# Kernel tuning notes

Measured on AMD Instinct MI355X. Metric: run time of the kernel, lower is better.

Reference implementation:

```python
"""Hybrid bidirectional encoder trunk (Hymba-style parallel head groups).

Each layer:
  h   = RMSNorm_pre(x)
  p   = h @ w_in                      # single combined input projection, columns split among groups
  yc  = short gated conv mixer on p[..., :3*D_CONV]   (8 heads x 64 channels)
  yf  = Re(2-D DFT over (positions, 64 group channels)) on p[..., 3*D_CONV:]  (8 channel groups x 64)
  m   = concat(HeadRMSNorm(yc), HeadRMSNorm(yf)) @ w_out
  x   = x + RMSNorm_post(m)
  f   = relu(RMSNorm_pre2(x) @ w_up)^2 @ w_down
  x   = x + RMSNorm_post2(f)

Inputs:  x_prompt (BATCH, SEQ, D_MODEL), x_sample (DEC_BATCH, DEC_SEQ, D_MODEL), per-layer weights stacked on a leading DEPTH axis.
Outputs: (y_prompt (BATCH, SEQ, D_MODEL), y_sample (DEC_BATCH, DEC_SEQ, D_MODEL)).
"""
import jax, jax.numpy as jnp
from jax import lax

D_MODEL = 1024
BATCH = 2
SEQ = 16384
DEPTH = 4
DEC_BATCH = 8
DEC_SEQ = 8192

D_MIX = D_MODEL
HEAD_DIM = 64
D_CONV = D_MIX // 2
D_FOURIER = D_MIX - D_CONV
N_CONV_HEADS = D_CONV // HEAD_DIM
N_FOURIER_GROUPS = D_FOURIER // HEAD_DIM
CONV_WIDTH = 3
D_FF = 4 * D_MODEL
D_IN_PROJ = 3 * D_CONV + D_FOURIER
EPS = 1e-6


def rms_norm(x, g):
    xf = x.astype(jnp.float32)
    y = xf * lax.rsqrt(jnp.mean(xf * xf, axis=-1, keepdims=True) + EPS)
    return (y * g.astype(jnp.float32)).astype(x.dtype)


def head_rms_norm(u, g, n_heads):
    b, s, d = u.shape
    uf = u.astype(jnp.float32).reshape(b, s, n_heads, d // n_heads)
    uf = uf * lax.rsqrt(jnp.mean(uf * uf, axis=-1, keepdims=True) + EPS)
    return (uf.reshape(b, s, d) * g.astype(jnp.float32)).astype(u.dtype)


def short_conv_mixer(u, conv_w):
    gate_b, gate_c, v = jnp.split(u, 3, axis=-1)
    z = gate_c * v
    zp = jnp.pad(z, ((0, 0), (1, 1), (0, 0)))
    conv = zp[:, :-2] * conv_w[0] + zp[:, 1:-1] * conv_w[1] + zp[:, 2:] * conv_w[2]
    return gate_b * conv


def fourier_mixer(u):
    b, s, d = u.shape
    ug = u.astype(jnp.float32).reshape(b, s, N_FOURIER_GROUPS, HEAD_DIM)
    yg = jnp.fft.fftn(ug, axes=(1, 3), norm="ortho").real
    return yg.reshape(b, s, d).astype(u.dtype)


def encoder_layer(x, g_mix_pre, w_in, conv_w, g_conv_out, g_fourier_out, w_out,
                  g_mix_post, g_mlp_pre, w_up, w_down, g_mlp_post):
    h = rms_norm(x, g_mix_pre)
    p = jnp.einsum("bsd,de->bse", h, w_in)
    yc = short_conv_mixer(p[..., :3 * D_CONV], conv_w)
    yf = fourier_mixer(p[..., 3 * D_CONV:])
    merged = jnp.concatenate(
        [head_rms_norm(yc, g_conv_out, N_CONV_HEADS),
         head_rms_norm(yf, g_fourier_out, N_FOURIER_GROUPS)], axis=-1)
    m = jnp.einsum("bse,ed->bsd", merged, w_out)
    x = x + rms_norm(m, g_mix_post)
    h2 = rms_norm(x, g_mlp_pre)
    a = jax.nn.relu(jnp.einsum("bsd,df->bsf", h2, w_up))
    f = jnp.einsum("bsf,fd->bsd", a * a, w_down)
    return x + rms_norm(f, g_mlp_post)


def run_trunk(x, g_mix_pre, w_in, conv_w, g_conv_out, g_fourier_out, w_out,
              g_mix_post, g_mlp_pre, w_up, w_down, g_mlp_post):
    for l in range(DEPTH):
        x = encoder_layer(x, g_mix_pre[l], w_in[l], conv_w[l], g_conv_out[l],
                          g_fourier_out[l], w_out[l], g_mix_post[l], g_mlp_pre[l],
                          w_up[l], w_down[l], g_mlp_post[l])
    return x


def setup_inputs(seed: int = 0) -> dict:
    key = jax.random.key(seed)
    ks = jax.random.split(key, 13)
    f32 = jnp.float32

    def gain(k, d):
        return 1.0 + 0.05 * jax.random.normal(k, (DEPTH, d), f32)

    return {
        "x_prompt": jax.random.normal(ks[0], (BATCH, SEQ, D_MODEL), f32),
        "x_sample": jax.random.normal(ks[1], (DEC_BATCH, DEC_SEQ, D_MODEL), f32),
        "g_mix_pre": gain(ks[2], D_MODEL),
        "w_in": jax.random.normal(ks[3], (DEPTH, D_MODEL, D_IN_PROJ), f32) * D_MODEL ** -0.5,
        "conv_w": jax.random.normal(ks[4], (DEPTH, CONV_WIDTH, D_CONV), f32) * CONV_WIDTH ** -0.5,
        "g_conv_out": gain(ks[5], D_CONV),
        "g_fourier_out": gain(ks[6], D_FOURIER),
        "w_out": jax.random.normal(ks[7], (DEPTH, D_MIX, D_MODEL), f32) * D_MIX ** -0.5,
        "g_mix_post": gain(ks[8], D_MODEL),
        "g_mlp_pre": gain(ks[9], D_MODEL),
        "w_up": jax.random.normal(ks[10], (DEPTH, D_MODEL, D_FF), f32) * D_MODEL ** -0.5,
        "w_down": jax.random.normal(ks[11], (DEPTH, D_FF, D_MODEL), f32) * D_FF ** -0.5,
        "g_mlp_post": gain(ks[12], D_MODEL),
    }


def reference(x_prompt, x_sample, g_mix_pre, w_in, conv_w, g_conv_out, g_fourier_out,
              w_out, g_mix_post, g_mlp_pre, w_up, w_down, g_mlp_post):
    y_prompt = run_trunk(x_prompt, g_mix_pre, w_in, conv_w, g_conv_out, g_fourier_out,
                         w_out, g_mix_post, g_mlp_pre, w_up, w_down, g_mlp_post)
    y_sample = run_trunk(x_sample, g_mix_pre, w_in, conv_w, g_conv_out, g_fourier_out,
                         w_out, g_mix_post, g_mlp_pre, w_up, w_down, g_mlp_post)
    return (y_prompt, y_sample)
```

## Files before the change

kernel.hip:

```cpp
#include <hip/hip_runtime.h>
#include <hip/hip_cooperative_groups.h>
#include <cstdio>
namespace cg = cooperative_groups;

#define LAS __attribute__((address_space(3)))
typedef unsigned short bf16_t;
typedef short bf16x8 __attribute__((ext_vector_type(8)));
typedef float f32x4 __attribute__((ext_vector_type(4)));
typedef float f32x2 __attribute__((ext_vector_type(2)));
typedef unsigned u32x4 __attribute__((ext_vector_type(4)));
typedef unsigned u32x2 __attribute__((ext_vector_type(2)));

constexpr int D = 1024, DIN = 2048, DFF = 4096, NL = 4;
constexpr int SP = 16384, BP = 2, SS = 8192, BS = 8;
constexpr int TP = BP * SP, TS = BS * SS, T = TP + TS;
constexpr float EPS = 1e-6f;
constexpr int NCH = 2;
constexpr int TCH = T / NCH;

constexpr size_t MiB = (size_t)1 << 20;
constexpr size_t WS_W = 1 * MiB;
constexpr size_t WL_IN = 0, WL_OUT = 4 * MiB, WL_UP = 6 * MiB, WL_DN = 14 * MiB, WL_SZ = 22 * MiB;
constexpr size_t WS_H = WS_W + NL * WL_SZ;
constexpr size_t WS_R = WS_H + (size_t)T * D * 2;
constexpr size_t WS_P = WS_R;
constexpr size_t WS_INTER = WS_R + (size_t)T * DIN * 2;
constexpr size_t WS_M = WS_R;
constexpr size_t WS_A = WS_R;
constexpr size_t WS_F = WS_INTER;
constexpr size_t WS_END = WS_INTER + (size_t)T * 256 * 8;

constexpr int LDS_STAGE = 131072, LDS_MISC = LDS_STAGE, LDS_BYTES = LDS_STAGE + 4096;
constexpr int NTHREADS = 512, NWAVES = 8;

struct Params {
    const float* xp; const float* xs; const float* g_mix_pre; const float* w_in; const float* conv_w;
    const float* g_conv_out; const float* g_fourier_out; const float* w_out; const float* g_mix_post;
    const float* g_mlp_pre; const float* w_up; const float* w_down; const float* g_mlp_post;
    float* out; unsigned char* ws;
};

__device__ __forceinline__ unsigned cvt_pk_bf16(float lo, float hi) { unsigned r; asm volatile("v_cvt_pk_bf16_f32 %0, %1, %2" : "=v"(r) : "v"(lo), "v"(hi)); return r; }
__device__ __forceinline__ float bf_lo(unsigned w) { return __uint_as_float(w << 16); }
__device__ __forceinline__ float bf_hi(unsigned w) { return __uint_as_float(w & 0xffff0000u); }
__device__ __forceinline__ float wave_sum(float v) {
#pragma unroll
    for (int o = 1; o < 64; o <<= 1) v += __shfl_xor(v, o);
    return v;
}
__device__ __forceinline__ void load8(const bf16_t* ptr, float (&v)[8]) {
    const u32x4 q = *(const u32x4*)ptr;
    v[0] = bf_lo(q.x); v[1] = bf_hi(q.x); v[2] = bf_lo(q.y); v[3] = bf_hi(q.y); v[4] = bf_lo(q.z); v[5] = bf_hi(q.z); v[6] = bf_lo(q.w); v[7] = bf_hi(q.w);
}

namespace pg8 {
constexpr int BM = 256, BK = 64, HALF = 128, HTB = HALF * BK * 2, STAGE_BYTES = 8 * HTB, NXCD = 8, WGM = 8;
__device__ __forceinline__ int lds_byte(int r, int c) { const int st = (r >> 4) * 2 + (c >> 5), rr = r & 15, cc = c & 31, ob = rr * 64 + cc * 2; return st * 1024 + (ob ^ (((ob >> 9) & 1) << 5)); }
__device__ __forceinline__ void stage_rc(int b, int& R, int& C) { const int st = b / 1024, sb = b % 1024, swz = sb ^ (((sb >> 9) & 1) << 5); R = (st >> 1) * 16 + swz / 64; C = (st & 1) * 32 + (swz % 64) / 2; }
__device__ __forceinline__ int perm32(int rho) { const int n = rho >> 4, i = rho & 15; return 8 * (i >> 2) + 4 * n + (i & 3); }

struct Unit { int pm, pn; };
struct Gemm { const bf16_t* A; const bf16_t* Bt; int M, N, K; };

struct StaticOrder {
    int nM, nN, nwg, G, c;
    __device__ void init(int M, int N, int G_, int c_) { nM = M / BM; nN = N / BM; nwg = nM * nN; G = G_; c = c_; }
    __device__ bool next(int i, Unit& u) const {
        const long L = (long)i * G + c; if (L >= nwg) return false;
        int wgid = (int)L; { const int q = nwg / NXCD, r = nwg % NXCD, xcd = wgid % NXCD, off = wgid / NXCD; wgid = (xcd < r ? xcd * (q + 1) : r * (q + 1) + (xcd - r) * q) + off; }
        const int nig = WGM * nN, gid = wgid / nig, fm = gid * WGM, gsz = (nM - fm) < WGM ? (nM - fm) : WGM;
        u.pm = fm + ((wgid % nig) % gsz); u.pn = (wgid % nig) / gsz; return true;
    }
};

struct EpiBf16 {
    bf16_t* O; int ldc; int act;
    __device__ __forceinline__ void operator()(const f32x4 (&acc)[2][2][4][2], const Unit& u, int wr, int wc, int fr, int fq) const {
        const int row0 = u.pm * BM + wr * 64 + fr; const int col0 = u.pn * BM + wc * 32 + 8 * fq;
#pragma unroll
        for (int ai = 0; ai < 2; ++ai)
#pragma unroll
            for (int m = 0; m < 4; ++m) { bf16_t* rowp = O + (size_t)(row0 + ai * HALF + m * 16) * ldc + col0;
#pragma unroll
                for (int bj = 0; bj < 2; ++bj) { f32x4 v0 = acc[ai][bj][m][0], v1 = acc[ai][bj][m][1];
                    if (act) {
#pragma unroll
                        for (int j = 0; j < 4; ++j) { const float a0 = fmaxf(v0[j], 0.f), a1 = fmaxf(v1[j], 0.f); v0[j] = a0 * a0; v1[j] = a1 * a1; } }
                    u32x4 w; w.x = cvt_pk_bf16(v0[0], v0[1]); w.y = cvt_pk_bf16(v0[2], v0[3]); w.z = cvt_pk_bf16(v1[0], v1[1]); w.w = cvt_pk_bf16(v1[2], v1[3]);
                    *(u32x4*)(rowp + bj * HALF) = w; } }
    }
};

template <class Epi, class Sched>
__device__ __forceinline__ void gemm_phase(LAS unsigned char* lds, const Gemm g, const Sched& S, const Epi& E) {
    int tid_ = threadIdx.x; asm volatile("" : "+v"(tid_));
    const int tid = tid_, wid = __builtin_amdgcn_readfirstlane(tid >> 6), lane = tid & 63, wr = wid >> 2, wc = wid & 3, fr = lane & 15, fq = lane >> 4;
    const int K = g.K, nt = K / BK;
    unsigned voffA[2], voffB[2];
#pragma unroll
    for (int i = 0; i < 2; ++i) { int R, C; stage_rc(tid * 16 + i * 8192, R, C); const int Rb = (R & ~31) + perm32(R & 31);
        voffA[i] = (unsigned)(R * K + C) * 2u; voffB[i] = (unsigned)(Rb * K + C) * 2u; }
    const size_t kstep = (size_t)(BK * 2);
    const size_t hstep = (size_t)HALF * K * 2;
    const size_t tstep = 2 * hstep;
    const unsigned ldsw = (unsigned)wid * 1024u;
    const int aoff = lds_byte(wr * 64 + fr, fq * 8), boff = lds_byte(wc * 32 + fr, fq * 8);
#define PG8_SA(b, h) (((b) * 2 + (h)) * HTB)
#define PG8_SB(b, h) ((4 + (b) * 2 + (h)) * HTB)
#define PG8_STAGE(bufoff, gbase, voff) do { _Pragma("unroll") for (int _i = 0; _i < 2; ++_i) \
        __builtin_amdgcn_global_load_lds((const unsigned*)((const char*)(gbase) + (voff)[_i]), (LAS unsigned*)(lds + (bufoff) + ldsw + _i * 8192), 16, 0, 0); } while (0)
#define PG8_LDA(dst, b, h) do { _Pragma("unroll") for (int m = 0; m < 4; ++m) _Pragma("unroll") for (int k = 0; k < 2; ++k) dst[m][k] = *(const LAS bf16x8*)(lds + PG8_SA(b, h) + aoff + m * 2048 + k * 1024); } while (0)
#define PG8_LDB(dst, b, h) do { _Pragma("unroll") for (int n = 0; n < 2; ++n) _Pragma("unroll") for (int k = 0; k < 2; ++k) dst[n][k] = *(const LAS bf16x8*)(lds + PG8_SB(b, h) + boff + n * 2048 + k * 1024); } while (0)
#define PG8_MMA(ai, bj, At, Bt) do { __builtin_amdgcn_s_setprio(1); _Pragma("unroll") for (int m = 0; m < 4; ++m) _Pragma("unroll") for (int n = 0; n < 2; ++n) _Pragma("unroll") for (int k = 0; k < 2; ++k) \
        acc[ai][bj][m][n] = __builtin_amdgcn_mfma_f32_16x16x32_bf16(Bt[n][k], At[m][k], acc[ai][bj][m][n], 0, 0, 0); __builtin_amdgcn_s_setprio(0); } while (0)
#define PG8_WAIT_V(n) asm volatile("s_waitcnt vmcnt(" #n ")" ::: "memory")
#define PG8_WAIT_L(n) asm volatile("s_waitcnt lgkmcnt(" #n ")" ::: "memory")
#define PG8_BAR __builtin_amdgcn_s_barrier()
#define PG8_SCHED __builtin_amdgcn_sched_barrier(0)
    Unit cur, nxt; int ui = 0;
    if (!S.next(0, cur)) return;
    f32x4 acc[2][2][4][2];
#pragma unroll
    for (int a = 0; a < 2; ++a)
#pragma unroll
        for (int b = 0; b < 2; ++b)
#pragma unroll
            for (int m = 0; m < 4; ++m)
#pragma unroll
                for (int n = 0; n < 2; ++n) acc[a][b][m][n] = (f32x4){0.f, 0.f, 0.f, 0.f};
    bf16x8 At[4][2], B0[2][2], B1[2][2];
    const char* cA = (const char*)g.A + (size_t)cur.pm * tstep; const char* cB = (const char*)g.Bt + (size_t)cur.pn * tstep;
    PG8_STAGE(PG8_SB(0, 0), cB, voffB); PG8_STAGE(PG8_SA(0, 0), cA, voffA); PG8_STAGE(PG8_SB(0, 1), cB + hstep, voffB); PG8_STAGE(PG8_SA(0, 1), cA + hstep, voffA);
    if (wr == 1) PG8_BAR;
    PG8_WAIT_V(4); PG8_BAR;
    PG8_STAGE(PG8_SB(1, 0), cB + kstep, voffB); PG8_STAGE(PG8_SA(1, 0), cA + kstep, voffA); PG8_STAGE(PG8_SB(1, 1), cB + hstep + kstep, voffB);
    PG8_WAIT_V(6); PG8_BAR;
    for (;;) {
        const bool has_next = S.next(ui + 1, nxt);
        const char* nA = has_next ? (const char*)g.A + (size_t)nxt.pm * tstep : cA; const char* nB = has_next ? (const char*)g.Bt + (size_t)nxt.pn * tstep : cB;
        for (int t = 0; t < nt; t += 2) {
            const bool last = (t == nt - 2);
            const char* a1 = cA + (size_t)(t + 1) * kstep;
            const char* a2 = last ? nA : cA + (size_t)(t + 2) * kstep; const char* b2 = last ? nB : cB + (size_t)(t + 2) * kstep;
            const char* a3 = a2 + kstep; const char* b3 = b2 + kstep;
            PG8_LDB(B0, 0, 0); PG8_SCHED; PG8_LDA(At, 0, 0); PG8_STAGE(PG8_SA(1, 1), a1 + hstep, voffA);
            PG8_WAIT_L(8); PG8_BAR; PG8_WAIT_L(0); PG8_MMA(0, 0, At, B0); PG8_BAR; PG8_SCHED;
            PG8_LDB(B1, 0, 1); PG8_STAGE(PG8_SB(0, 0), b2, voffB);
            PG8_BAR; PG8_WAIT_L(0); PG8_MMA(0, 1, At, B1); PG8_BAR;
            PG8_LDA(At, 0, 1); PG8_STAGE(PG8_SA(0, 0), a2, voffA);
            PG8_BAR; PG8_WAIT_L(0); PG8_MMA(1, 0, At, B0); PG8_BAR; PG8_SCHED;
            PG8_STAGE(PG8_SB(0, 1), b2 + hstep, voffB);
            PG8_WAIT_V(6); PG8_BAR; PG8_MMA(1, 1, At, B1); PG8_BAR;
            PG8_LDB(B0, 1, 0); PG8_SCHED; PG8_LDA(At, 1, 0); PG8_STAGE(PG8_SA(0, 1), a2 + hstep, voffA);
            PG8_WAIT_L(8); PG8_BAR; PG8_WAIT_L(0); PG8_MMA(0, 0, At, B0); PG8_BAR; PG8_SCHED;
            PG8_LDB(B1, 1, 1); PG8_STAGE(PG8_SB(1, 0), b3, voffB);
            PG8_BAR; PG8_WAIT_L(0); PG8_MMA(0, 1, At, B1); PG8_BAR;
            PG8_LDA(At, 1, 1); PG8_STAGE(PG8_SA(1, 0), a3, voffA);
            PG8_BAR; PG8_WAIT_L(0); PG8_MMA(1, 0, At, B0); PG8_BAR; PG8_SCHED;
            PG8_STAGE(PG8_SB(1, 1), b3 + hstep, voffB);
            PG8_WAIT_V(6); PG8_BAR; PG8_MMA(1, 1, At, B1); PG8_BAR;
        }
        E(acc, cur, wr, wc, fr, fq);
        if (!has_next) break;
#pragma unroll
        for (int a = 0; a < 2; ++a)
#pragma unroll
            for (int b = 0; b < 2; ++b)
#pragma unroll
                for (int m = 0; m < 4; ++m)
#pragma unroll
                    for (int n = 0; n < 2; ++n) acc[a][b][m][n] = (f32x4){0.f, 0.f, 0.f, 0.f};
        cur = nxt; cA = nA; cB = nB; ++ui;
    }
    PG8_WAIT_V(0);
    if (wr == 0) PG8_BAR;
    PG8_BAR;
#undef PG8_SA
#undef PG8_SB
#undef PG8_STAGE
#undef PG8_LDA
#undef PG8_LDB
#undef PG8_MMA
#undef PG8_WAIT_V
#undef PG8_WAIT_L
#undef PG8_BAR
#undef PG8_SCHED
}
}

__device__ __forceinline__ void p0_transpose_item(const float* W, int K, int ldN, int nblk, bf16_t* WT, const float* gain, LAS float* scr, int item, int lane) {
    const int kb = item / nblk, nb = item % nblk, k0 = 64 * kb, n0 = 32 * nb;
#pragma unroll 8
    for (int i = 0; i < 32; ++i) { const int kk = 2 * i + (lane >> 5); const float gk = gain ? gain[k0 + kk] : 1.f;
        scr[kk * 33 + (lane & 31)] = W[(size_t)(k0 + kk) * ldN + n0 + (lane & 31)] * gk; }
    asm volatile("s_waitcnt lgkmcnt(0)" ::: "memory");
    const int c = lane & 7;
#pragma unroll
    for (int j = 0; j < 4; ++j) { const int n = (lane >> 3) + 8 * j; const LAS float* s = scr + (8 * c) * 33 + n;
        u32x4 o; o.x = cvt_pk_bf16(s[0 * 33], s[1 * 33]); o.y = cvt_pk_bf16(s[2 * 33], s[3 * 33]); o.z = cvt_pk_bf16(s[4 * 33], s[5 * 33]); o.w = cvt_pk_bf16(s[6 * 33], s[7 * 33]);
        *(u32x4*)(WT + (size_t)(n0 + n) * K + k0 + 8 * c) = o; }
    asm volatile("s_waitcnt lgkmcnt(0)" ::: "memory");
}
__device__ __forceinline__ void p0_fold_item(const float* Win  , const float* gpre, bf16_t* WT  , const LAS float* tab, int item, int lane) {
    const int kb = item >> 3, g = item & 7, k = kb * 64 + lane;
    const float gk = gpre[k] * 0.125f;
    const f32x4* src = (const f32x4*)(Win + (size_t)k * DIN + 1536 + g * 64);
    float row[64];
#pragma unroll
    for (int i = 0; i < 16; ++i) { const f32x4 v = src[i]; row[4 * i] = v.x * gk; row[4 * i + 1] = v.y * gk; row[4 * i + 2] = v.z * gk; row[4 * i + 3] = v.w * gk; }
    for (int j = 0; j < 64; ++j) {
        const int cj = (j == 0) ? 0 : (j == 1 ? 32 : (j >> 1)), off = (j >= 2 && (j & 1)) ? 16 : 0;
        float acc = 0.f;
#pragma unroll
        for (int d = 0; d < 64; ++d) acc += row[d] * tab[(cj * d + off) & 63];
        WT[(size_t)(1536 + g * 64 + j) * D + k] = (bf16_t)(cvt_pk_bf16(acc, 0.f) & 0xffffu);
    }
}
__device__ __forceinline__ void rms_row_to_bf16(const float* xrow, bf16_t* orow, int lane) {
    const f32x4* xr = (const f32x4*)xrow + lane;
    f32x4 v[4]; float s = 0.f;
#pragma unroll
    for (int j = 0; j < 4; ++j) { v[j] = xr[64 * j]; s += (v[j].x * v[j].x + v[j].y * v[j].y) + (v[j].z * v[j].z + v[j].w * v[j].w); }
    const float rstd = rsqrtf(wave_sum(s) * (1.f / D) + EPS);
    u32x2* o8 = (u32x2*)orow + lane;
#pragma unroll
    for (int j = 0; j < 4; ++j) { u32x2 w; w.x = cvt_pk_bf16(v[j].x * rstd, v[j].y * rstd); w.y = cvt_pk_bf16(v[j].z * rstd, v[j].w * rstd); o8[64 * j] = w; }
}

__device__ __forceinline__ void row_pass_row(const float* xrow, const bf16_t* mrow, const float* gain, float* xdst, bf16_t* hdst, bool write_h, int lane) {
    const f32x4* xr = (const f32x4*)xrow + lane; const u32x2* mr = (const u32x2*)mrow + lane; const f32x4* gr = (const f32x4*)gain + lane;
    f32x4 x[4], m[4]; float s = 0.f;
#pragma unroll
    for (int j = 0; j < 4; ++j) { x[j] = xr[64 * j]; const u32x2 w = mr[64 * j]; m[j] = (f32x4){bf_lo(w.x), bf_hi(w.x), bf_lo(w.y), bf_hi(w.y)};
        s += (m[j].x * m[j].x + m[j].y * m[j].y) + (m[j].z * m[j].z + m[j].w * m[j].w); }
    const float rm = rsqrtf(wave_sum(s) * (1.f / D) + EPS);
    float s1 = 0.f;
#pragma unroll
    for (int j = 0; j < 4; ++j) { const f32x4 gg = gr[64 * j]; x[j] = x[j] + m[j] * rm * gg; s1 += (x[j].x * x[j].x + x[j].y * x[j].y) + (x[j].z * x[j].z + x[j].w * x[j].w); }
    f32x4* xo = (f32x4*)xdst + lane;
#pragma unroll
    for (int j = 0; j < 4; ++j) xo[64 * j] = x[j];
    if (write_h) {
        const float r1 = rsqrtf(wave_sum(s1) * (1.f / D) + EPS);
        u32x2* o8 = (u32x2*)hdst + lane;
#pragma unroll
        for (int j = 0; j < 4; ++j) { u32x2 w; w.x = cvt_pk_bf16(x[j].x * r1, x[j].y * r1); w.y = cvt_pk_bf16(x[j].z * r1, x[j].w * r1); o8[64 * j] = w; }
    }
}

__device__ __forceinline__ void conv_wave_item(const bf16_t* p, const float* cw, bf16_t* Hm, int t0, int pos0, int S, int lane) {
    float w0[8], w1[8], w2[8];
    { const f32x4* a = (const f32x4*)(cw + lane * 8); const f32x4* b = (const f32x4*)(cw + 512 + lane * 8); const f32x4* c = (const f32x4*)(cw + 1024 + lane * 8);
#pragma unroll
      for (int h = 0; h < 2; ++h) { const f32x4 va = a[h], vb = b[h], vc = c[h];
#pragma unroll
        for (int k = 0; k < 4; ++k) { w0[4 * h + k] = va[k]; w1[4 * h + k] = vb[k]; w2[4 * h + k] = vc[k]; } } }
    float zp[8], zc[8], zn[8], ga[8], gb[8];
    const bf16_t* base = p + (size_t)t0 * DIN + lane * 8;
    if (pos0 == 0) {
#pragma unroll
        for (int k = 0; k < 8; ++k) zp[k] = 0.f;
    } else { load8(base - DIN + 512, ga); load8(base - DIN + 1024, gb);
#pragma unroll
        for (int k = 0; k < 8; ++k) zp[k] = ga[k] * gb[k]; }
    load8(base + 512, ga); load8(base + 1024, gb);
#pragma unroll
    for (int k = 0; k < 8; ++k) zc[k] = ga[k] * gb[k];
#pragma unroll 4
    for (int i = 0; i < 16; ++i) {
        const bf16_t* r = base + (size_t)i * DIN;
        if (pos0 + i + 1 == S) {
#pragma unroll
            for (int k = 0; k < 8; ++k) zn[k] = 0.f;
        } else { load8(r + DIN + 512, ga); load8(r + DIN + 1024, gb);
#pragma unroll
            for (int k = 0; k < 8; ++k) zn[k] = ga[k] * gb[k]; }
        load8(r, gb);
        float y[8], ss = 0.f;
#pragma unroll
        for (int k = 0; k < 8; ++k) { y[k] = gb[k] * (zp[k] * w0[k] + zc[k] * w1[k] + zn[k] * w2[k]); ss += y[k] * y[k]; }
        ss += __shfl_xor(ss, 1); ss += __shfl_xor(ss, 2); ss += __shfl_xor(ss, 4);
        const float rs = rsqrtf(ss * (1.f / 64.f) + EPS);
        u32x4 o; o.x = cvt_pk_bf16(y[0] * rs, y[1] * rs); o.y = cvt_pk_bf16(y[2] * rs, y[3] * rs); o.z = cvt_pk_bf16(y[4] * rs, y[5] * rs); o.w = cvt_pk_bf16(y[6] * rs, y[7] * rs);
        *(u32x4*)(Hm + (size_t)(t0 + i) * D + lane * 8) = o;
#pragma unroll
        for (int k = 0; k < 8; ++k) { zp[k] = zc[k]; zc[k] = zn[k]; }
    }
}

__device__ __forceinline__ LAS f32x2* fft_stages(LAS f32x2* X, LAS f32x2* Y, const LAS f32x2* tw, int ntile, int log2n, int tid) {
    const int n = 1 << log2n, half = n >> 1, twsh = 7 - log2n;
    const int total = ntile * half * 32;
    for (int st = 0; st < log2n; ++st) {
        const int s = 1 << st;
        for (int idx = tid; idx < total; idx += NTHREADS) {
            const int c = idx & 31, jj = idx >> 5, tile = jj >> (log2n - 1), j = jj & (half - 1);
            const int p = j >> st, base = tile * n * 32;
            const f32x2 a = X[base + j * 32 + c], b = X[base + (j + half) * 32 + c];
            const f32x2 w = tw[(p << st) << twsh];
            const f32x2 sm = a + b, df = a - b;
            const int o = base + (j + s * p) * 32 + c;
            Y[o] = sm;
            Y[o + s * 32] = (f32x2){df.x * w.x - df.y * w.y, df.x * w.y + df.y * w.x};
        }
        __syncthreads();
        LAS f32x2* t = X; X = Y; Y = t;
    }
    return X;
}
__device__ __forceinline__ int seq_base(int bs) { return bs < BP ? bs * SP : TP + (bs - BP) * SS; }

__device__ __forceinline__ void fft_pass1_item(const bf16_t* p, f32x2* inter, LAS unsigned char* lds, const LAS f32x2* tw, int item, int tid) {
    int bs, g, n2, S, log2N2;
    if (item < 2048) { bs = item >> 10; const int r = item & 1023; n2 = r >> 3; g = r & 7; S = SP; log2N2 = 7; }
    else { const int it = item - 2048; bs = BP + (it >> 9); const int r = it & 511; n2 = r >> 3; g = r & 7; S = SS; log2N2 = 6; }
    const int N2 = 1 << log2N2, tb = seq_base(bs);
    LAS f32x2* X = (LAS f32x2*)lds; LAS f32x2* Y = (LAS f32x2*)(lds + 65536);
#pragma unroll
    for (int i = 0; i < 2; ++i) { const int q = tid + NTHREADS * i, row = q >> 3, ch = q & 7;
        const u32x4 v = *(const u32x4*)(p + (size_t)(tb + N2 * row + n2) * DIN + 1536 + g * 64 + ch * 8);
        LAS f32x4* dst = (LAS f32x4*)(X + row * 32 + ch * 4);
        dst[0] = (f32x4){bf_lo(v.x), bf_hi(v.x), bf_lo(v.y), bf_hi(v.y)}; dst[1] = (f32x4){bf_lo(v.z), bf_hi(v.z), bf_lo(v.w), bf_hi(v.w)}; }
    __syncthreads();
    const LAS f32x2* R = fft_stages(X, Y, tw, 1, 7, tid);
    f32x2* ob = inter + (size_t)tb * 256 + (size_t)g * S * 32;
    const float invS = 1.f / (float)S;
#pragma unroll
    for (int i = 0; i < 8; ++i) { const int idx = tid + NTHREADS * i, c = idx & 31, k1 = idx >> 5;
        const f32x2 v = R[k1 * 32 + c];
        float sn, cs; sincospif(-2.0f * (float)(n2 * k1) * invS, &sn, &cs);
        ob[(size_t)(k1 * N2 + n2) * 32 + c] = (f32x2){v.x * cs - v.y * sn, v.x * sn + v.y * cs}; }
    __syncthreads();
}

__device__ __forceinline__ void fft_pass2_item(const f32x2* inter, bf16_t* Hm, LAS unsigned char* lds, const LAS f32x2* tw, int item, int tid) {
    int bs, g, ip, S, log2N2;
    if (item < 1024) { bs = item >> 9; const int r = item & 511; g = r >> 6; ip = r & 63; S = SP; log2N2 = 7; }
    else { const int it = item - 1024; bs = BP + (it >> 9); const int r = it & 511; g = r >> 6; ip = r & 63; S = SS; log2N2 = 6; }
    const int N2 = 1 << log2N2, tb = seq_base(bs);
    const int k1a = ip == 0 ? 0 : ip, k1b = ip == 0 ? 64 : 128 - ip;
    LAS f32x2* X = (LAS f32x2*)lds; LAS f32x2* Y = (LAS f32x2*)(lds + 65536);
    const f32x2* ib = inter + (size_t)tb * 256 + (size_t)g * S * 32;
    const int chunks = N2 * 16;
    for (int idx = tid; idx < 2 * chunks; idx += NTHREADS) { const int h = idx >= chunks, r = idx - h * chunks;
        const f32x4 v = ((const f32x4*)(ib + (size_t)((h ? k1b : k1a) * N2) * 32))[r];
        ((LAS f32x4*)(X + h * N2 * 32))[r] = v; }
    __syncthreads();
    const LAS f32x2* R = fft_stages(X, Y, tw, 2, log2N2, tid);
    LAS bf16_t* Ost = (LAS bf16_t*)((R == X) ? Y : X);
    const float sc = rsqrtf((float)S);
    for (int idx = tid; idx < 2 * N2 * 32; idx += NTHREADS) {
        const int c = idx & 31, tl = idx >> 5, h = tl >> log2N2, k2 = tl & (N2 - 1);
        const int ph = (ip == 0) ? h : 1 - h;
        const int k2p = (ip == 0 && h == 0) ? ((N2 - k2) & (N2 - 1)) : (N2 - 1 - k2);
        const f32x2 own = R[(h * N2 + k2) * 32 + c], par = R[(ph * N2 + k2p) * 32 + c];
        float v1 = (c == 0) ? 0.5f * (own.x + par.x) : own.x, v2 = (c == 0) ? 0.5f * (own.y + par.y) : par.x;
        v1 *= sc; v2 *= sc;
        float ss = v1 * v1 + v2 * v2;
        ss += __shfl_xor(ss, 1); ss += __shfl_xor(ss, 2); ss += __shfl_xor(ss, 4); ss += __shfl_xor(ss, 8); ss += __shfl_xor(ss, 16);
        const float rs = rsqrtf(ss * (1.f / 64.f) + EPS);
        Ost[tl * 64 + c] = (bf16_t)(cvt_pk_bf16(v1 * rs, 0.f) & 0xffffu);
        Ost[tl * 64 + (c == 0 ? 32 : 64 - c)] = (bf16_t)(cvt_pk_bf16(v2 * rs, 0.f) & 0xffffu);
    }
    __syncthreads();
    for (int idx = tid; idx < 2 * N2 * 8; idx += NTHREADS) {
        const int tl = idx >> 3, ch = idx & 7, h = tl >> log2N2, k2 = tl & (N2 - 1);
        const int tok = tb + (h ? k1b : k1a) + 128 * k2;
        *(u32x4*)(Hm + (size_t)tok * D + 512 + g * 64 + ch * 8) = ((const LAS u32x4*)Ost)[idx];
    }
    __syncthreads();
}


#define XB_TMO      128
#define XB_XCNT(j)  (256  + 64 * (j))
#define XB_XSUB(j)  (1280 + 64 * (j))
#define XB_XGEN(j)  (2304 + 64 * (j))
#define XB_TOP      3328
#define XB_TOPGEN   3392
#define XCD_BAR_WORDS 3456
#define XB_SPIN_CAP (1u << 20)
__device__ __forceinline__ unsigned xb_ld(unsigned* p)              { return __hip_atomic_load(p, __ATOMIC_RELAXED, __HIP_MEMORY_SCOPE_AGENT); }
__device__ __forceinline__ unsigned xb_add(unsigned* p, unsigned v) { return __hip_atomic_fetch_add(p, v, __ATOMIC_RELAXED, __HIP_MEMORY_SCOPE_AGENT); }
__device__ __forceinline__ unsigned xb_xcc_id() { return (unsigned)__builtin_amdgcn_s_getreg((3 << 11) | 20) & 0xFu; }
#define XB_SPIN(cond, bar) do { unsigned _sp = 0; while (cond) { __builtin_amdgcn_s_sleep(1); \
    if ((++_sp & 255u) == 0u) { if (xb_ld(&(bar)[XB_TMO])) break; if (_sp > XB_SPIN_CAP) { atomicAdd(&(bar)[XB_TMO], 1u); break; } } } } while (0)
struct XcdBarrier { unsigned* bar; unsigned x; volatile LAS unsigned* st; };
__device__ __forceinline__ XcdBarrier xcd_barrier_post(unsigned* bar, volatile LAS unsigned* st) {
    XcdBarrier b; b.bar = bar; b.x = xb_xcc_id(); b.st = st;
    if (threadIdx.x == 0) (void)xb_add(&bar[XB_XCNT(b.x)], 1u);
    return b;
}
__device__ __forceinline__ void xcd_barrier_complete(unsigned* bar, unsigned x, unsigned& nloc, unsigned& nx) {
    const unsigned G = gridDim.x * gridDim.y * gridDim.z;
    unsigned sum, cnt, mine, sp = 0u;
    for (;;) {
        sum = 0u; cnt = 0u; mine = 0u;
#pragma unroll
        for (unsigned j = 0; j < 16; ++j) { const unsigned c = xb_ld(&bar[XB_XCNT(j)]); sum += c; cnt += (c > 0u) ? 1u : 0u; mine = (j == x) ? c : mine; }
        if (sum == G) break;
        __builtin_amdgcn_s_sleep(1);
        if ((++sp & 255u) == 0u) { if (xb_ld(&bar[XB_TMO])) break; if (sp > XB_SPIN_CAP) { atomicAdd(&bar[XB_TMO], 1u); break; } }
    }
    nloc = mine > 0u ? mine : 1u; nx = cnt > 0u ? cnt : 1u;
}
__device__ __forceinline__ void xcd_barrier(const XcdBarrier& b) {
    asm volatile("s_waitcnt vmcnt(0)" ::: "memory");
    __syncthreads();
    if (threadIdx.x == 0) {
        unsigned* bar = b.bar;
        __builtin_amdgcn_s_waitcnt(0);
        unsigned nloc = b.st[0], nx = b.st[1];
        if (nloc == 0u) { xcd_barrier_complete(bar, b.x, nloc, nx); b.st[0] = nloc; b.st[1] = nx; }
        const unsigned old = xb_add(&bar[XB_XSUB(b.x)], 1u);
        const unsigned gen = old / nloc;
        if (old + 1u == (gen + 1u) * nloc) {
            __builtin_amdgcn_fence(__ATOMIC_RELEASE, "agent");
            asm volatile("s_waitcnt vmcnt(0)" ::: "memory");
            const unsigned og = xb_add(&bar[XB_TOP], 1u);
            const unsigned tg = og / nx;
            if (og + 1u == (tg + 1u) * nx) xb_add(&bar[XB_TOPGEN], 1u);
            else XB_SPIN(xb_ld(&bar[XB_TOPGEN]) == tg, bar);
            __builtin_amdgcn_fence(__ATOMIC_ACQUIRE, "agent");
            xb_add(&bar[XB_XGEN(b.x)], 1u);
            asm volatile("s_waitcnt vmcnt(0)" ::: "memory");
        } else {
            XB_SPIN(xb_ld(&bar[XB_XGEN(b.x)]) == gen, bar);
            __builtin_amdgcn_fence(__ATOMIC_ACQUIRE, "agent");
            asm volatile("s_waitcnt vmcnt(0)" ::: "memory");
        }
    }
    __syncthreads();
}

__global__ void __launch_bounds__(NTHREADS, 2) fwd_megakernel(Params P) {
    extern __shared__ __attribute__((aligned(16))) unsigned char shm[];
    cg::grid_group grid = cg::this_grid();
    LAS unsigned char* lds = (LAS unsigned char*)shm;
    const int G = gridDim.x, bid = blockIdx.x, NGW = G * NWAVES;
#define FRESH() int tid = threadIdx.x; asm volatile("" : "+v"(tid)); const int lane = tid & 63, wave = __builtin_amdgcn_readfirstlane(tid >> 6), gw = bid * NWAVES + wave; (void)lane; (void)gw
#define TAB ((LAS float*)(lds + LDS_MISC))
#define TWD ((LAS f32x2*)(lds + LDS_MISC + 512))
    { FRESH();
      if (tid < 64) { TAB[tid] = cospif((float)tid * (1.f / 32.f)); float sn, cs; sincospif((float)tid * (1.f / 64.f), &sn, &cs); TWD[tid] = (f32x2){cs, -sn}; }
      if (tid < 4) ((volatile LAS unsigned*)(lds + LDS_MISC + 1024))[tid] = 0u; }
    __syncthreads();
    const XcdBarrier xbar = xcd_barrier_post((unsigned*)P.ws, (volatile LAS unsigned*)(lds + LDS_MISC + 1024));
#define GSYNC() xcd_barrier(xbar)

    unsigned char* ws = P.ws;
#define Hb ((bf16_t*)(ws + WS_H))
#define Pb ((bf16_t*)(ws + WS_P))
#define Ib ((f32x2*)(ws + WS_INTER))
#define Mb ((bf16_t*)(ws + WS_M))
#define Ab ((bf16_t*)(ws + WS_A))
#define Fb ((bf16_t*)(ws + WS_F))

    {
        FRESH();
        LAS float* scr = (LAS float*)(lds + wave * 8704);
        constexpr int I_IN = 16 * 48, I_OUT = 16 * 32, I_UP = 16 * 128, I_DN = 64 * 32, I_F = 128, I_L = I_IN + I_OUT + I_UP + I_DN + I_F;
        for (int it = gw; it < NL * I_L; it += NGW) {
            const int l = it / I_L; int r = it % I_L;
            bf16_t* Wl = (bf16_t*)(ws + WS_W + (size_t)l * WL_SZ);
            const float* win = P.w_in + (size_t)l * D * DIN;
            if (r < I_IN) { p0_transpose_item(win, D, DIN, 48, Wl + WL_IN / 2, P.g_mix_pre + l * D, scr, r, lane); continue; } r -= I_IN;
            if (r < I_OUT) {
                const int kb = r / 32; const float* gsrc = kb < 8 ? P.g_conv_out + l * 512 : P.g_fourier_out + l * 512 - 512;
                p0_transpose_item(P.w_out + (size_t)l * D * D, D, D, 32, Wl + WL_OUT / 2, gsrc, scr, r, lane); continue; } r -= I_OUT;
            if (r < I_UP) { p0_transpose_item(P.w_up + (size_t)l * D * DFF, D, DFF, 128, Wl + WL_UP / 2, P.g_mlp_pre + l * D, scr, r, lane); continue; } r -= I_UP;
            if (r < I_DN) { p0_transpose_item(P.w_down + (size_t)l * DFF * D, DFF, D, 32, Wl + WL_DN / 2, nullptr, scr, r, lane); continue; } r -= I_DN;
            p0_fold_item(win, P.g_mix_pre + l * D, Wl + WL_IN / 2, TAB, r, lane);
        }
        for (int t = gw; t < T; t += NGW) rms_row_to_bf16(t < TP ? P.xp + (size_t)t * D : P.xs + (size_t)(t - TP) * D, Hb + (size_t)t * D, lane);
    }
    grid.sync();

    for (int l = 0; l < NL; ++l) {
        const bf16_t* Wl = (const bf16_t*)(ws + WS_W + (size_t)l * WL_SZ);
        { pg8::Gemm g{Hb, Wl + WL_IN / 2, T, DIN, D}; pg8::StaticOrder S; S.init(T, DIN, G, bid); pg8::EpiBf16 E{Pb, DIN, 0};
          pg8::gemm_phase(lds, g, S, E); }
        GSYNC();
        {
            FRESH();
            constexpr int NCONV = T / 128, NP1 = 2048 + 4096;
            for (int it = bid; it < NCONV + NP1; it += G) {
                if (it < NCONV) { const int t0 = it * 128 + wave * 16; const int S = t0 < TP ? SP : SS; const int pos0 = t0 < TP ? (t0 & (SP - 1)) : ((t0 - TP) & (SS - 1));
                    conv_wave_item(Pb, P.conv_w + (size_t)l * 3 * 512, Hb, t0, pos0, S, lane); }
                else fft_pass1_item(Pb, Ib, lds, TWD, it - NCONV, tid);
            }
        }
        GSYNC();
        { FRESH();
          for (int it = bid; it < 1024 + 4096; it += G) fft_pass2_item(Ib, Hb, lds, TWD, it, tid); }
        GSYNC();
        { pg8::Gemm g{Hb, Wl + WL_OUT / 2, T, D, D}; pg8::StaticOrder S; S.init(T, D, G, bid); pg8::EpiBf16 E{Mb, D, 0};
          pg8::gemm_phase(lds, g, S, E); }
        GSYNC();
        { FRESH();
          for (int t = gw; t < T; t += NGW) {
            const float* xr = (l == 0) ? (t < TP ? P.xp + (size_t)t * D : P.xs + (size_t)(t - TP) * D) : P.out + (size_t)t * D;
            row_pass_row(xr, Mb + (size_t)t * D, P.g_mix_post + l * D, P.out + (size_t)t * D, Hb + (size_t)t * D, true, lane);
          } }
        GSYNC();
        for (int ch = 0; ch < NCH; ++ch) {
            { pg8::Gemm g{Hb + (size_t)ch * TCH * D, Wl + WL_UP / 2, TCH, DFF, D}; pg8::StaticOrder S; S.init(TCH, DFF, G, bid); pg8::EpiBf16 E{Ab, DFF, 1};
              pg8::gemm_phase(lds, g, S, E); }
            GSYNC();
            { pg8::Gemm g{Ab, Wl + WL_DN / 2, TCH, D, DFF}; pg8::StaticOrder S; S.init(TCH, D, G, bid); pg8::EpiBf16 E{Fb + (size_t)ch * TCH * D, D, 0};
              pg8::gemm_phase(lds, g, S, E); }
            GSYNC();
        }
        { FRESH();
          for (int t = gw; t < T; t += NGW)
            row_pass_row(P.out + (size_t)t * D, Fb + (size_t)t * D, P.g_mlp_post + l * D, P.out + (size_t)t * D, Hb + (size_t)t * D, l + 1 < NL, lane); }
        if (l + 1 < NL) GSYNC();
    }
}

extern "C" void kernel_launch(void* const* d_in, const int* in_sizes, int n_in, void* d_out, int out_size, void* d_ws, size_t ws_size, hipStream_t stream) {
    static int grid_blocks = 0;
    if (grid_blocks == 0) {
        if (n_in != 13 || out_size != T * D || ws_size < WS_END) { fprintf(stderr, "kernel_launch: unexpected shapes (n_in %d, out %d, ws %zu, need %zu)\n", n_in, out_size, ws_size, (size_t)WS_END); grid_blocks = -1; return; }
        int dev = 0, cus = 0, per_cu = 0;
        hipGetDevice(&dev);
        hipDeviceGetAttribute(&cus, hipDeviceAttributeMultiprocessorCount, dev);
        if (hipFuncSetAttribute((const void*)fwd_megakernel, hipFuncAttributeMaxDynamicSharedMemorySize, LDS_BYTES) != hipSuccess) { fprintf(stderr, "kernel_launch: hipFuncSetAttribute failed\n"); grid_blocks = -1; return; }
        hipOccupancyMaxActiveBlocksPerMultiprocessor(&per_cu, (const void*)fwd_megakernel, NTHREADS, LDS_BYTES);
        if (per_cu < 1) { fprintf(stderr, "kernel_launch: occupancy query says %d blocks per CU\n", per_cu); per_cu = 1; }
        grid_blocks = cus * per_cu;
    }
    if (grid_blocks < 0) return;
    Params p{};
    p.xp = (const float*)d_in[0]; p.xs = (const float*)d_in[1]; p.g_mix_pre = (const float*)d_in[2]; p.w_in = (const float*)d_in[3]; p.conv_w = (const float*)d_in[4];
    p.g_conv_out = (const float*)d_in[5]; p.g_fourier_out = (const float*)d_in[6]; p.w_out = (const float*)d_in[7]; p.g_mix_post = (const float*)d_in[8];
    p.g_mlp_pre = (const float*)d_in[9]; p.w_up = (const float*)d_in[10]; p.w_down = (const float*)d_in[11]; p.g_mlp_post = (const float*)d_in[12];
    p.out = (float*)d_out; p.ws = (unsigned char*)d_ws;
    if (hipMemsetAsync(d_ws, 0, 16384, stream) != hipSuccess) { fprintf(stderr, "kernel_launch: memset failed\n"); return; }
    void* args[] = {&p};
    hipError_t e = hipLaunchCooperativeKernel((const void*)fwd_megakernel, dim3(grid_blocks), dim3(NTHREADS), args, LDS_BYTES, stream);
    if (e != hipSuccess) fprintf(stderr, "cooperative launch failed: %s (grid %d)\n", hipGetErrorString(e), grid_blocks);
}
```

Measured before the change: 12.71 ms.

## Keep residual stream in bf16 and apply RMSNorm scale in GEMM epilogue

The residual stream is now stored as bf16 (Xb) instead of fp32 in the output buffer. The per-row rsqrt is computed in the row pass and applied in the input and up-projection GEMM epilogues, so the separate normalized copy of x is no longer written. The row pass handles four rows per wave with 128-bit loads, and the P and activation buffers are aliased onto the output buffer. This cuts fp32 residual traffic and the extra normalized-activation writes, at the cost of bf16 rounding accumulating in the residual across layers.

```diff
diff --git a/kernel.hip b/kernel.hip
--- a/kernel.hip
+++ b/kernel.hip
@@ -21,14 +21,12 @@
 constexpr size_t MiB = (size_t)1 << 20;
 constexpr size_t WS_W = 1 * MiB;
 constexpr size_t WL_IN = 0, WL_OUT = 4 * MiB, WL_UP = 6 * MiB, WL_DN = 14 * MiB, WL_SZ = 22 * MiB;
-constexpr size_t WS_H = WS_W + NL * WL_SZ;
-constexpr size_t WS_R = WS_H + (size_t)T * D * 2;
-constexpr size_t WS_P = WS_R;
-constexpr size_t WS_INTER = WS_R + (size_t)T * DIN * 2;
-constexpr size_t WS_M = WS_R;
-constexpr size_t WS_A = WS_R;
-constexpr size_t WS_F = WS_INTER;
-constexpr size_t WS_END = WS_INTER + (size_t)T * 256 * 8;
+constexpr size_t WS_X = WS_W + NL * WL_SZ;
+constexpr size_t WS_H = WS_X + (size_t)T * D * 2;
+constexpr size_t WS_INTER = WS_H + (size_t)T * D * 2;
+constexpr size_t WS_MF = WS_INTER + (size_t)T * 256 * 8;
+constexpr size_t WS_RS = WS_MF + (size_t)T * D * 2;
+constexpr size_t WS_END = WS_RS + 1 * MiB;
 
 constexpr int LDS_STAGE = 131072, LDS_MISC = LDS_STAGE, LDS_BYTES = LDS_STAGE + 4096;
 constexpr int NTHREADS = 512, NWAVES = 8;
@@ -74,15 +72,15 @@
 };
 
 struct EpiBf16 {
-    bf16_t* O; int ldc; int act;
+    bf16_t* O; int ldc; int act; const float* rs;
     __device__ __forceinline__ void operator()(const f32x4 (&acc)[2][2][4][2], const Unit& u, int wr, int wc, int fr, int fq) const {
         const int row0 = u.pm * BM + wr * 64 + fr; const int col0 = u.pn * BM + wc * 32 + 8 * fq;
 #pragma unroll
         for (int ai = 0; ai < 2; ++ai)
 #pragma unroll
-            for (int m = 0; m < 4; ++m) { bf16_t* rowp = O + (size_t)(row0 + ai * HALF + m * 16) * ldc + col0;
-#pragma unroll
-                for (int bj = 0; bj < 2; ++bj) { f32x4 v0 = acc[ai][bj][m][0], v1 = acc[ai][bj][m][1];
+            for (int m = 0; m < 4; ++m) { bf16_t* rowp = O + (size_t)(row0 + ai * HALF + m * 16) * ldc + col0; const float sc = rs ? rs[row0 + ai * HALF + m * 16] : 1.f;
+#pragma unroll
+                for (int bj = 0; bj < 2; ++bj) { f32x4 v0 = acc[ai][bj][m][0] * sc, v1 = acc[ai][bj][m][1] * sc;
                     if (act) {
 #pragma unroll
                         for (int j = 0; j < 4; ++j) { const float a0 = fmaxf(v0[j], 0.f), a1 = fmaxf(v1[j], 0.f); v0[j] = a0 * a0; v1[j] = a1 * a1; } }
@@ -216,7 +214,7 @@
         WT[(size_t)(1536 + g * 64 + j) * D + k] = (bf16_t)(cvt_pk_bf16(acc, 0.f) & 0xffffu);
     }
 }
-__device__ __forceinline__ void rms_row_to_bf16(const float* xrow, bf16_t* orow, int lane) {
+__device__ __forceinline__ void x_row_init(const float* xrow, bf16_t* orow, float* rs, int lane) {
     const f32x4* xr = (const f32x4*)xrow + lane;
     f32x4 v[4]; float s = 0.f;
 #pragma unroll
@@ -224,27 +222,49 @@
     const float rstd = rsqrtf(wave_sum(s) * (1.f / D) + EPS);
     u32x2* o8 = (u32x2*)orow + lane;
 #pragma unroll
-    for (int j = 0; j < 4; ++j) { u32x2 w; w.x = cvt_pk_bf16(v[j].x * rstd, v[j].y * rstd); w.y = cvt_pk_bf16(v[j].z * rstd, v[j].w * rstd); o8[64 * j] = w; }
-}
-
-__device__ __forceinline__ void row_pass_row(const float* xrow, const bf16_t* mrow, const float* gain, float* xdst, bf16_t* hdst, bool write_h, int lane) {
-    const f32x4* xr = (const f32x4*)xrow + lane; const u32x2* mr = (const u32x2*)mrow + lane; const f32x4* gr = (const f32x4*)gain + lane;
-    f32x4 x[4], m[4]; float s = 0.f;
-#pragma unroll
-    for (int j = 0; j < 4; ++j) { x[j] = xr[64 * j]; const u32x2 w = mr[64 * j]; m[j] = (f32x4){bf_lo(w.x), bf_hi(w.x), bf_lo(w.y), bf_hi(w.y)};
-        s += (m[j].x * m[j].x + m[j].y * m[j].y) + (m[j].z * m[j].z + m[j].w * m[j].w); }
-    const float rm = rsqrtf(wave_sum(s) * (1.f / D) + EPS);
-    float s1 = 0.f;
-#pragma unroll
-    for (int j = 0; j < 4; ++j) { const f32x4 gg = gr[64 * j]; x[j] = x[j] + m[j] * rm * gg; s1 += (x[j].x * x[j].x + x[j].y * x[j].y) + (x[j].z * x[j].z + x[j].w * x[j].w); }
-    f32x4* xo = (f32x4*)xdst + lane;
-#pragma unroll
-    for (int j = 0; j < 4; ++j) xo[64 * j] = x[j];
-    if (write_h) {
-        const float r1 = rsqrtf(wave_sum(s1) * (1.f / D) + EPS);
-        u32x2* o8 = (u32x2*)hdst + lane;
-#pragma unroll
-        for (int j = 0; j < 4; ++j) { u32x2 w; w.x = cvt_pk_bf16(x[j].x * r1, x[j].y * r1); w.y = cvt_pk_bf16(x[j].z * r1, x[j].w * r1); o8[64 * j] = w; }
+    for (int j = 0; j < 4; ++j) { u32x2 w; w.x = cvt_pk_bf16(v[j].x, v[j].y); w.y = cvt_pk_bf16(v[j].z, v[j].w); o8[64 * j] = w; }
+    if (lane == 0) *rs = rstd;
+}
+
+template <int NR>
+__device__ __forceinline__ void row_pass_rows(bf16_t* X, const bf16_t* MF, const float* gain, float* rs, float* outf, int t0, int lane) {
+    u32x4 xa[NR][2], ma[NR][2];
+#pragma unroll
+    for (int r = 0; r < NR; ++r) { const u32x4* xr = (const u32x4*)(X + (size_t)(t0 + r) * D); const u32x4* mr = (const u32x4*)(MF + (size_t)(t0 + r) * D);
+        xa[r][0] = xr[lane]; xa[r][1] = xr[64 + lane]; ma[r][0] = mr[lane]; ma[r][1] = mr[64 + lane]; }
+    float g[16];
+    { const f32x4* g0 = (const f32x4*)(gain + lane * 8); const f32x4* g1 = (const f32x4*)(gain + 512 + lane * 8);
+#pragma unroll
+      for (int h = 0; h < 2; ++h) { const f32x4 a = g0[h], b = g1[h];
+#pragma unroll
+        for (int k = 0; k < 4; ++k) { g[4 * h + k] = a[k]; g[8 + 4 * h + k] = b[k]; } } }
+#pragma unroll
+    for (int r = 0; r < NR; ++r) {
+        float x[16], m[16];
+#pragma unroll
+        for (int h = 0; h < 2; ++h) { const u32x4 xq = xa[r][h], mq = ma[r][h];
+            x[8 * h + 0] = bf_lo(xq.x); x[8 * h + 1] = bf_hi(xq.x); x[8 * h + 2] = bf_lo(xq.y); x[8 * h + 3] = bf_hi(xq.y); x[8 * h + 4] = bf_lo(xq.z); x[8 * h + 5] = bf_hi(xq.z); x[8 * h + 6] = bf_lo(xq.w); x[8 * h + 7] = bf_hi(xq.w);
+            m[8 * h + 0] = bf_lo(mq.x); m[8 * h + 1] = bf_hi(mq.x); m[8 * h + 2] = bf_lo(mq.y); m[8 * h + 3] = bf_hi(mq.y); m[8 * h + 4] = bf_lo(mq.z); m[8 * h + 5] = bf_hi(mq.z); m[8 * h + 6] = bf_lo(mq.w); m[8 * h + 7] = bf_hi(mq.w); }
+        float sm = 0.f;
+#pragma unroll
+        for (int k = 0; k < 16; ++k) sm += m[k] * m[k];
+        const float rm = rsqrtf(wave_sum(sm) * (1.f / D) + EPS);
+        float s1 = 0.f;
+#pragma unroll
+        for (int k = 0; k < 16; ++k) { x[k] = x[k] + m[k] * rm * g[k]; s1 += x[k] * x[k]; }
+        if (outf) {
+            f32x4* o = (f32x4*)(outf + (size_t)(t0 + r) * D);
+            o[lane * 2] = (f32x4){x[0], x[1], x[2], x[3]}; o[lane * 2 + 1] = (f32x4){x[4], x[5], x[6], x[7]};
+            o[128 + lane * 2] = (f32x4){x[8], x[9], x[10], x[11]}; o[128 + lane * 2 + 1] = (f32x4){x[12], x[13], x[14], x[15]};
+        } else {
+            const float r1 = rsqrtf(wave_sum(s1) * (1.f / D) + EPS);
+            u32x4* xo = (u32x4*)(X + (size_t)(t0 + r) * D);
+            u32x4 w0, w1;
+            w0.x = cvt_pk_bf16(x[0], x[1]); w0.y = cvt_pk_bf16(x[2], x[3]); w0.z = cvt_pk_bf16(x[4], x[5]); w0.w = cvt_pk_bf16(x[6], x[7]);
+            w1.x = cvt_pk_bf16(x[8], x[9]); w1.y = cvt_pk_bf16(x[10], x[11]); w1.z = cvt_pk_bf16(x[12], x[13]); w1.w = cvt_pk_bf16(x[14], x[15]);
+            xo[lane] = w0; xo[64 + lane] = w1;
+            if (lane == 0) rs[t0 + r] = r1;
+        }
     }
 }
 
@@ -449,12 +469,13 @@
 #define GSYNC() xcd_barrier(xbar)
 
     unsigned char* ws = P.ws;
+#define Xb ((bf16_t*)(ws + WS_X))
 #define Hb ((bf16_t*)(ws + WS_H))
-#define Pb ((bf16_t*)(ws + WS_P))
+#define Pb ((bf16_t*)P.out)
 #define Ib ((f32x2*)(ws + WS_INTER))
-#define Mb ((bf16_t*)(ws + WS_M))
-#define Ab ((bf16_t*)(ws + WS_A))
-#define Fb ((bf16_t*)(ws + WS_F))
+#define MFb ((bf16_t*)(ws + WS_MF))
+#define Ab ((bf16_t*)P.out)
+#define RSb ((float*)(ws + WS_RS))
 
     {
         FRESH();
@@ -472,13 +493,13 @@
             if (r < I_DN) { p0_transpose_item(P.w_down + (size_t)l * DFF * D, DFF, D, 32, Wl + WL_DN / 2, nullptr, scr, r, lane); continue; } r -= I_DN;
             p0_fold_item(win, P.g_mix_pre + l * D, Wl + WL_IN / 2, TAB, r, lane);
         }
-        for (int t = gw; t < T; t += NGW) rms_row_to_bf16(t < TP ? P.xp + (size_t)t * D : P.xs + (size_t)(t - TP) * D, Hb + (size_t)t * D, lane);
+        for (int t = gw; t < T; t += NGW) x_row_init(t < TP ? P.xp + (size_t)t * D : P.xs + (size_t)(t - TP) * D, Xb + (size_t)t * D, RSb + t, lane);
     }
     grid.sync();
 
     for (int l = 0; l < NL; ++l) {
         const bf16_t* Wl = (const bf16_t*)(ws + WS_W + (size_t)l * WL_SZ);
-        { pg8::Gemm g{Hb, Wl + WL_IN / 2, T, DIN, D}; pg8::StaticOrder S; S.init(T, DIN, G, bid); pg8::EpiBf16 E{Pb, DIN, 0};
+        { pg8::Gemm g{Xb, Wl + WL_IN / 2, T, DIN, D}; pg8::StaticOrder S; S.init(T, DIN, G, bid); pg8::EpiBf16 E{Pb, DIN, 0, RSb};
           pg8::gemm_phase(lds, g, S, E); }
         GSYNC();
         {
@@ -494,26 +515,23 @@
         { FRESH();
           for (int it = bid; it < 1024 + 4096; it += G) fft_pass2_item(Ib, Hb, lds, TWD, it, tid); }
         GSYNC();
-        { pg8::Gemm g{Hb, Wl + WL_OUT / 2, T, D, D}; pg8::StaticOrder S; S.init(T, D, G, bid); pg8::EpiBf16 E{Mb, D, 0};
+        { pg8::Gemm g{Hb, Wl + WL_OUT / 2, T, D, D}; pg8::StaticOrder S; S.init(T, D, G, bid); pg8::EpiBf16 E{MFb, D, 0, nullptr};
           pg8::gemm_phase(lds, g, S, E); }
         GSYNC();
         { FRESH();
-          for (int t = gw; t < T; t += NGW) {
-            const float* xr = (l == 0) ? (t < TP ? P.xp + (size_t)t * D : P.xs + (size_t)(t - TP) * D) : P.out + (size_t)t * D;
-            row_pass_row(xr, Mb + (size_t)t * D, P.g_mix_post + l * D, P.out + (size_t)t * D, Hb + (size_t)t * D, true, lane);
-          } }
+          for (int t = gw * 4; t < T; t += NGW * 4) row_pass_rows<4>(Xb, MFb, P.g_mix_post + l * D, RSb, nullptr, t, lane); }
         GSYNC();
         for (int ch = 0; ch < NCH; ++ch) {
-            { pg8::Gemm g{Hb + (size_t)ch * TCH * D, Wl + WL_UP / 2, TCH, DFF, D}; pg8::StaticOrder S; S.init(TCH, DFF, G, bid); pg8::EpiBf16 E{Ab, DFF, 1};
+            { pg8::Gemm g{Xb + (size_t)ch * TCH * D, Wl + WL_UP / 2, TCH, DFF, D}; pg8::StaticOrder S; S.init(TCH, DFF, G, bid); pg8::EpiBf16 E{Ab, DFF, 1, RSb + ch * TCH};
               pg8::gemm_phase(lds, g, S, E); }
             GSYNC();
-            { pg8::Gemm g{Ab, Wl + WL_DN / 2, TCH, D, DFF}; pg8::StaticOrder S; S.init(TCH, D, G, bid); pg8::EpiBf16 E{Fb + (size_t)ch * TCH * D, D, 0};
+            { pg8::Gemm g{Ab, Wl + WL_DN / 2, TCH, D, DFF}; pg8::StaticOrder S; S.init(TCH, D, G, bid); pg8::EpiBf16 E{MFb + (size_t)ch * TCH * D, D, 0, nullptr};
               pg8::gemm_phase(lds, g, S, E); }
             GSYNC();
         }
         { FRESH();
-          for (int t = gw; t < T; t += NGW)
-            row_pass_row(P.out + (size_t)t * D, Fb + (size_t)t * D, P.g_mlp_post + l * D, P.out + (size_t)t * D, Hb + (size_t)t * D, l + 1 < NL, lane); }
+          float* outf = (l + 1 < NL) ? nullptr : P.out;
+          for (int t = gw * 4; t < T; t += NGW * 4) row_pass_rows<4>(Xb, MFb, P.g_mlp_post + l * D, RSb, outf, t, lane); }
         if (l + 1 < NL) GSYNC();
     }
 }
```

Measured after the change: 11.92 ms. -6.2%, faster.
